# Optimization experiments

Measured on AMD Instinct MI355X. Metric: run time of the kernel, lower is better.

## Reference

```python
import math
import jax
import jax.numpy as jnp
from jax import lax

D_MODEL = 1024
BATCH = 32
SEQ = 2048
DEPTH = 4

GRID_W = 64
CTX_LEN = 256
N_MIXERS = 4
EPS = 1e-6
ROPE_THETA = 10000.0
Q_BLOCK = 128
NEG_INF = -1e30

MLA_HEADS = 16
MLA_NOPE = 64
MLA_ROPE = 32
MLA_QK = MLA_NOPE + MLA_ROPE
MLA_V = 64
MLA_Q_LORA = 384
MLA_KV_LORA = 256

S5_GROUP = 16
S5_GROUPS = D_MODEL // S5_GROUP
S5_STATE = 64
S5_DT_MIN = 1e-3
S5_DT_MAX = 1e-1

NA_HEADS = 16
NA_HEAD_DIM = D_MODEL // NA_HEADS
NA_WIN_H = 8
NA_WIN_W = 16

GQA_HEADS = 8
GQA_KV_HEADS = 2
GQA_HEAD_DIM = D_MODEL // GQA_HEADS

FFN_HIDDEN = -(-(8 * D_MODEL) // (3 * 256)) * 256


def rmsnorm(x, g):
    xf = x.astype(jnp.float32)
    y = xf * lax.rsqrt(jnp.mean(xf * xf, axis=-1, keepdims=True) + EPS)
    return (y * g.astype(jnp.float32)).astype(x.dtype)


def modulate(x, g, shift, scale):
    return rmsnorm(x, g) * (1 + scale) + shift


def ada_terms(cvec, w, b):
    m = jax.nn.silu(cvec) @ w + b
    return jnp.split(m[..., None, :], 6, axis=-1)


def swiglu(h, w_in, w_out):
    a, b = jnp.split(h @ w_in, 2, axis=-1)
    return (jax.nn.silu(a) * b) @ w_out


def axial_rope_tables(n_tokens, rot_dim):
    t = jnp.arange(n_tokens, dtype=jnp.int32)
    axis_dim = rot_dim // 2
    inv_freq = ROPE_THETA ** (-jnp.arange(0, axis_dim, 2, dtype=jnp.float32) / axis_dim)

    def table(pos):
        ang = pos.astype(jnp.float32)[:, None] * inv_freq[None, :]
        return jnp.cos(ang), jnp.sin(ang)

    return table(t // GRID_W), table(t % GRID_W)


def rotate_pairs(x, cos, sin):
    d2 = x.shape[-1] // 2
    x1, x2 = x[..., :d2], x[..., d2:]
    c, s = cos[:, None, :], sin[:, None, :]
    return jnp.concatenate([x1 * c - x2 * s, x1 * s + x2 * c], axis=-1).astype(x.dtype)


def apply_axial_rope(x, tables):
    (cos_r, sin_r), (cos_c, sin_c) = tables
    half = x.shape[-1] // 2
    return jnp.concatenate([rotate_pairs(x[..., :half], cos_r, sin_r),
                            rotate_pairs(x[..., half:], cos_c, sin_c)], axis=-1)


def ctx_attention(q, k, v):
    B, C, H, dk = q.shape
    Hk = k.shape[2]
    qg = q.reshape(B, C, Hk, H // Hk, dk)
    s = jnp.einsum('bqkgd,bnkd->bkgqn', qg, k).astype(jnp.float32) * (dk ** -0.5)
    p = jax.nn.softmax(s, axis=-1).astype(v.dtype)
    o = jnp.einsum('bkgqn,bnkd->bqkgd', p, v)
    return o.reshape(B, C, H, v.shape[-1])


def latent_attention(q, kc, vc, kl, vl):
    B, S, H, dk = q.shape
    Hk = kl.shape[2]
    G = H // Hk
    dv = vl.shape[-1]
    k = jnp.concatenate([kc, kl], axis=1)
    v = jnp.concatenate([vc, vl], axis=1)
    nb = S // Q_BLOCK
    qb = q.reshape(B, nb, Q_BLOCK, Hk, G, dk).transpose(1, 0, 2, 3, 4, 5)
    scale = dk ** -0.5

    def one_block(qi):
        s = jnp.einsum('bqkgd,bnkd->bkgqn', qi, k).astype(jnp.float32) * scale
        p = jax.nn.softmax(s, axis=-1).astype(v.dtype)
        return jnp.einsum('bkgqn,bnkd->bqkgd', p, v)

    o = lax.map(one_block, qb)
    return o.transpose(1, 0, 2, 3, 4, 5).reshape(B, S, H, dv)


def qk_normed_qkv(h, w_qkv, n_q, n_kv, dh, g_qn, g_kn, tables, need_q):
    B, L, _ = h.shape
    q_cols = n_q * dh
    if need_q:
        z = h @ w_qkv
        q = rmsnorm(z[..., :q_cols].reshape(B, L, n_q, dh), g_qn)
        kv = z[..., q_cols:]
    else:
        q = None
        kv = h @ w_qkv[:, q_cols:]
    k = rmsnorm(kv[..., :n_kv * dh].reshape(B, L, n_kv, dh), g_kn)
    v = kv[..., n_kv * dh:].reshape(B, L, n_kv, dh)
    if tables is not None:
        k = apply_axial_rope(k, tables)
        if need_q:
            q = apply_axial_rope(q, tables)
    return q, k, v


def mla_queries(h, w_in, g_q, w_uq, g_qn, tables):
    B, L, _ = h.shape
    cq = rmsnorm(h @ w_in[:, :MLA_Q_LORA], g_q)
    q = rmsnorm((cq @ w_uq).reshape(B, L, MLA_HEADS, MLA_QK), g_qn)
    if tables is not None:
        q = jnp.concatenate([q[..., :MLA_NOPE], apply_axial_rope(q[..., MLA_NOPE:], tables)], axis=-1)
    return q


def mla_keys_values(h, w_in, g_kv, w_ukv, g_kn, tables):
    B, L, _ = h.shape
    z = h @ w_in[:, MLA_Q_LORA:]
    ckv = rmsnorm(z[..., :MLA_KV_LORA], g_kv)
    k_rope = jnp.broadcast_to(z[..., None, MLA_KV_LORA:], (B, L, MLA_HEADS, MLA_ROPE))
    kv = (ckv @ w_ukv).reshape(B, L, MLA_HEADS, MLA_NOPE + MLA_V)
    k = rmsnorm(jnp.concatenate([kv[..., :MLA_NOPE], k_rope], axis=-1), g_kn)
    if tables is not None:
        k = jnp.concatenate([k[..., :MLA_NOPE], apply_axial_rope(k[..., MLA_NOPE:], tables)], axis=-1)
    return k, kv[..., MLA_NOPE:]


def mla_mixer(hc, hl, w_in, g_q, g_kv, w_uq, w_ukv, g_qn, g_kn, w_o, tables, ctx_out):
    B, S, _ = hl.shape
    kc, vc = mla_keys_values(hc, w_in, g_kv, w_ukv, g_kn, None)
    kl, vl = mla_keys_values(hl, w_in, g_kv, w_ukv, g_kn, tables)
    ql = mla_queries(hl, w_in, g_q, w_uq, g_qn, tables)
    yl = latent_attention(ql, kc, vc, kl, vl).reshape(B, S, MLA_HEADS * MLA_V) @ w_o
    yc = None
    if ctx_out:
        qc = mla_queries(hc, w_in, g_q, w_uq, g_qn, None)
        yc = ctx_attention(qc, kc, vc).reshape(B, hc.shape[1], MLA_HEADS * MLA_V) @ w_o
    return yc, yl


def s5_discretise(a_re, a_im, log_dt, b_re, b_im):
    f32 = jnp.float32
    a_re, a_im = a_re.astype(f32), a_im.astype(f32)
    b_re, b_im = b_re.astype(f32), b_im.astype(f32)
    dt = jnp.exp(log_dt.astype(f32))[:, None]
    mag = jnp.exp(dt * a_re)
    ab_re = mag * jnp.cos(dt * a_im)
    ab_im = mag * jnp.sin(dt * a_im)
    den = a_re * a_re + a_im * a_im
    nr = ab_re - 1.0
    f_re = (nr * a_re + ab_im * a_im) / den
    f_im = (ab_im * a_re - nr * a_im) / den
    bb_re = f_re[..., None] * b_re - f_im[..., None] * b_im
    bb_im = f_re[..., None] * b_im + f_im[..., None] * b_re
    return ab_re, ab_im, bb_re, bb_im


def complex_affine_combine(e1, e2):
    a1r, a1i, b1r, b1i = e1
    a2r, a2i, b2r, b2i = e2
    return (a2r * a1r - a2i * a1i, a2r * a1i + a2i * a1r,
            a2r * b1r - a2i * b1i + b2r, a2r * b1i + a2i * b1r + b2i)


def s5_scan(ab_re, ab_im, bu_re, bu_im, reverse):
    L = bu_re.shape[1]
    a_re = jnp.broadcast_to(ab_re, (1, L) + ab_re.shape)
    a_im = jnp.broadcast_to(ab_im, (1, L) + ab_im.shape)
    _, _, h_re, h_im = lax.associative_scan(complex_affine_combine, (a_re, a_im, bu_re, bu_im),
                                            reverse=reverse, axis=1)
    return h_re, h_im


def s5_drive(u, bb_re, bb_im):
    return (jnp.einsum('blgc,gpc->blgp', u, bb_re), jnp.einsum('blgc,gpc->blgp', u, bb_im))


def s5_readout(h_re, h_im, c_re, c_im):
    return jnp.einsum('blgp,gcp->blgc', h_re, c_re) - jnp.einsum('blgp,gcp->blgc', h_im, c_im)


def s5_glu(y, w_glu):
    g = jax.nn.gelu(y)
    a, b = jnp.split(g @ w_glu, 2, axis=-1)
    return a * jax.nn.sigmoid(b)


def s5_mixer(hc, hl, a_re, a_im, log_dt, b_re, b_im, c_re, c_im, d_skip, w_glu, ctx_out):
    f32 = jnp.float32
    B, S, D = hl.shape
    C = hc.shape[1]
    uc = hc.astype(f32).reshape(B, C, S5_GROUPS, S5_GROUP)
    ul = hl.astype(f32).reshape(B, S, S5_GROUPS, S5_GROUP)
    yl = d_skip.astype(f32) * hl.astype(f32)
    yc = d_skip.astype(f32) * hc.astype(f32) if ctx_out else None
    for direction in range(2):
        reverse = direction == 1
        ab_re, ab_im, bb_re, bb_im = s5_discretise(a_re[direction], a_im[direction], log_dt[direction],
                                                   b_re[direction], b_im[direction])
        cr, ci = c_re[direction].astype(f32), c_im[direction].astype(f32)
        bc_re, bc_im = s5_drive(uc, bb_re, bb_im)
        sc_re, sc_im = s5_scan(ab_re, ab_im, bc_re, bc_im, reverse)
        edge_c = 0 if reverse else C - 1
        h0_re, h0_im = sc_re[:, edge_c], sc_im[:, edge_c]
        bl_re, bl_im = s5_drive(ul, bb_re, bb_im)
        edge_l = S - 1 if reverse else 0
        bl_re = bl_re.at[:, edge_l].add(ab_re * h0_re - ab_im * h0_im)
        bl_im = bl_im.at[:, edge_l].add(ab_re * h0_im + ab_im * h0_re)
        sl_re, sl_im = s5_scan(ab_re, ab_im, bl_re, bl_im, reverse)
        yl = yl + s5_readout(sl_re, sl_im, cr, ci).reshape(B, S, D)
        if ctx_out:
            yc = yc + s5_readout(sc_re, sc_im, cr, ci).reshape(B, C, D)
    out_l = s5_glu(yl.astype(hl.dtype), w_glu)
    out_c = s5_glu(yc.astype(hc.dtype), w_glu) if ctx_out else None
    return out_c, out_l


def na_mixer(hc, hl, w_qkv, g_qn, g_kn, rpb, w_o, ctx_out):
    B, S, _ = hl.shape
    rows = S // GRID_W
    kh = min(NA_WIN_H, rows)
    qc, kc, vc = qk_normed_qkv(hc, w_qkv, NA_HEADS, NA_HEADS, NA_HEAD_DIM, g_qn, g_kn, None, ctx_out)
    ql, kl, vl = qk_normed_qkv(hl, w_qkv, NA_HEADS, NA_HEADS, NA_HEAD_DIM, g_qn, g_kn, None, True)
    grid = (B, rows, GRID_W, NA_HEADS, NA_HEAD_DIM)
    q_grid, k_grid, v_grid = ql.reshape(grid), kl.reshape(grid), vl.reshape(grid)
    j = jnp.arange(GRID_W)
    col_start = jnp.clip(j - NA_WIN_W // 2, 0, GRID_W - NA_WIN_W)
    col_ok = (j[None, :] >= col_start[:, None]) & (j[None, :] < col_start[:, None] + NA_WIN_W)
    col_idx = jnp.clip(j[None, :] - j[:, None] + NA_WIN_W - 1, 0, 2 * NA_WIN_W - 2)
    key_ok = jnp.broadcast_to(col_ok[:, None, :], (GRID_W, kh, GRID_W)).reshape(GRID_W, kh * GRID_W)
# ... rest of the reference not shown
```

## Files before the change

### kernel.hip

```cpp
#include <hip/hip_runtime.h>
#include <hip/hip_cooperative_groups.h>
#include <cstdio>
#include <cstring>
namespace cg = cooperative_groups;

#define DI __device__ __forceinline__
#define LAS __attribute__((address_space(3)))
typedef unsigned short bf16_t;
typedef short bf16x8 __attribute__((ext_vector_type(8)));
typedef short s16x4 __attribute__((ext_vector_type(4)));
typedef float f32x4 __attribute__((ext_vector_type(4)));
typedef float f32x16 __attribute__((ext_vector_type(16)));
typedef unsigned u32x4 __attribute__((ext_vector_type(4)));
typedef unsigned u32x2 __attribute__((ext_vector_type(2)));
typedef __bf16 bf2_t __attribute__((ext_vector_type(2)));
typedef float f2_t __attribute__((ext_vector_type(2)));

constexpr int NB = 32, SEQ = 2048, CTXL = 256, TT = 2304, NR = NB * TT, DM = 1024, FH = 2816;
constexpr float EPS = 1e-6f, LOG2E = 1.4426950408889634f, L2_10000 = 13.287712379549449f;
constexpr int LDS_BYTES = 133120 + 64 + 8192;

enum { I_X, I_C, I_CTX, I_CCTX, I_ADAW, I_ADAB, I_NMIX, I_NFFN, I_FWIN, I_FWOUT,
       I_MWIN, I_MGQ, I_MGKV, I_MWUQ, I_MWUKV, I_MGQN, I_MGKN, I_MWO,
       I_SARE, I_SAIM, I_SLDT, I_SBRE, I_SBIM, I_SCRE, I_SCIM, I_SD, I_SWGLU,
// ... 712 lines not shown
        const float* sc = sh + 1024;
        f32x4 a[4];
        a[0] = *(const f32x4*)(src + lane * 8); a[1] = *(const f32x4*)(src + lane * 8 + 4);
        a[2] = *(const f32x4*)(src + 512 + lane * 8); a[3] = *(const f32x4*)(src + 512 + lane * 8 + 4);
        float ss = 0.f;
#pragma unroll
        for (int i = 0; i < 4; ++i)
#pragma unroll
            for (int j = 0; j < 4; ++j) ss += a[i][j] * a[i][j];
        ss = wsum(ss);
        const float r = rsqrtf(ss * (1.f / 1024.f) + EPS);
        if (copy) {
            float* dst = (t < CTXL ? ctx_out : lat_out) + ro;
            *(f32x4*)(dst + lane * 8) = a[0]; *(f32x4*)(dst + lane * 8 + 4) = a[1];
            *(f32x4*)(dst + 512 + lane * 8) = a[2]; *(f32x4*)(dst + 512 + lane * 8 + 4) = a[3];
        }
#pragma unroll
        for (int hf = 0; hf < 2; ++hf) {
            const int c0 = hf * 512 + lane * 8;
            float y[8];
#pragma unroll
            for (int q = 0; q < 2; ++q) {
                const f32x4 gv = *(const f32x4*)(g + c0 + q * 4), sv = *(const f32x4*)(sc + c0 + q * 4), hv = *(const f32x4*)(sh + c0 + q * 4);
#pragma unroll
                for (int j = 0; j < 4; ++j) y[q * 4 + j] = a[hf * 2 + q][j] * r * gv[j] * (1.f + sv[j]) + hv[j];
            }
            *(u32x4*)(H + ((size_t)row << 10) + c0) = pack8(y);
        }
    }
}

DI void mla_rope8(float* v, int sub, int s) {
    const float pos = (float)((sub < 2) ? (s >> 6) : (s & 63));
    const bool isx2 = sub & 1;
#pragma unroll
    for (int i = 0; i < 8; ++i) {
        const float other = __shfl_xor(v[i], 1);
        const float ang = pos * fexp2(-(float)i * (L2_10000 / 8.f));
        const float c = __cosf(ang), sn = __sinf(ang);
        v[i] = isx2 ? (other * sn + v[i] * c) : (v[i] * c - other * sn);
    }
}

DI void mla_r2(bf16_t* QB, bf16_t* KV, const bf16_t* Z, const float* gqn, const float* gkn) {
    const int TIDX = otid(); const int BIDX = obid(); (void)TIDX; (void)BIDX;
    const int wave = TIDX >> 6, lane = TIDX & 63, hd = lane >> 2, sub = lane & 3;
    for (int row = BIDX * 8 + wave; row < NR; row += gridDim.x * 8) {
        const int b = row / TT, t = row - b * TT; const bool latent = t >= CTXL; const int s = t - CTXL;
        const bf16_t* z = Z + (size_t)row * 768;
        bf16_t* qp = QB + (size_t)row * 1536 + hd * 96;
        bf16_t* kp = KV + (size_t)row * 2560 + hd * 160;
        unsigned zq[3];
#pragma unroll
        for (int i = 0; i < 3; ++i) zq[i] = *(const unsigned*)(z + lane * 6 + 2 * i);
        const u32x2 zk = *(const u32x2*)(z + 384 + lane * 4);
        const u32x4 q0 = *(const u32x4*)(qp + sub * 16), q1 = *(const u32x4*)(qp + sub * 16 + 8), q2 = *(const u32x4*)(qp + 64 + sub * 8);
        const u32x4 k0 = *(const u32x4*)(kp + sub * 16), k1 = *(const u32x4*)(kp + sub * 16 + 8);
        const u32x4 v0 = *(const u32x4*)(kp + 64 + sub * 16), v1 = *(const u32x4*)(kp + 64 + sub * 16 + 8);
        const u32x4 k2 = *(const u32x4*)(z + 640 + sub * 8);
        asm volatile("s_waitcnt vmcnt(0)" ::: "memory");
        float sq0 = 0.f, sk0 = 0.f;
#pragma unroll
        for (int i = 0; i < 3; ++i) { const float a0 = bf_lo(zq[i]), a1 = bf_hi(zq[i]); sq0 += a0 * a0 + a1 * a1; }
        { const float a0 = bf_lo(zk[0]), a1 = bf_hi(zk[0]), a2 = bf_lo(zk[1]), a3 = bf_hi(zk[1]); sk0 = a0 * a0 + a1 * a1 + a2 * a2 + a3 * a3; }
        sq0 = wsum(sq0); sk0 = wsum(sk0);
        const float rq0 = rsqrtf(sq0 * (1.f / 384.f) + EPS), rk0 = rsqrtf(sk0 * (1.f / 256.f) + EPS);
        float qn[16], qr[8], kn[16], kr[8], vv[16];
        unpack8(q0, qn); unpack8(q1, qn + 8); unpack8(q2, qr);
        unpack8(k0, kn); unpack8(k1, kn + 8); unpack8(k2, kr);
        unpack8(v0, vv); unpack8(v1, vv + 8);
#pragma unroll
        for (int i = 0; i < 16; ++i) { qn[i] *= rq0; kn[i] *= rk0; vv[i] *= rk0; }
#pragma unroll
        for (int i = 0; i < 8; ++i) qr[i] *= rq0;
        float sq = 0.f, sk = 0.f;
#pragma unroll
        for (int i = 0; i < 16; ++i) { sq += qn[i] * qn[i]; sk += kn[i] * kn[i]; }
#pragma unroll
        for (int i = 0; i < 8; ++i) { sq += qr[i] * qr[i]; sk += kr[i] * kr[i]; }
        sq += __shfl_xor(sq, 1); sq += __shfl_xor(sq, 2);
        sk += __shfl_xor(sk, 1); sk += __shfl_xor(sk, 2);
        const float rq = rsqrtf(sq * (1.f / 96.f) + EPS), rk = rsqrtf(sk * (1.f / 96.f) + EPS);
#pragma unroll
        for (int i = 0; i < 16; ++i) { qn[i] *= rq * gqn[sub * 16 + i]; kn[i] *= rk * gkn[sub * 16 + i]; }
#pragma unroll
        for (int i = 0; i < 8; ++i) { qr[i] *= rq * gqn[64 + sub * 8 + i]; kr[i] *= rk * gkn[64 + sub * 8 + i]; }
        if (latent) { mla_rope8(qr, sub, s); mla_rope8(kr, sub, s); }
        *(u32x4*)(qp + sub * 16) = pack8(qn); *(u32x4*)(qp + sub * 16 + 8) = pack8(qn + 8); *(u32x4*)(qp + 64 + sub * 8) = pack8(qr);
        *(u32x4*)(kp + sub * 16) = pack8(kn); *(u32x4*)(kp + sub * 16 + 8) = pack8(kn + 8); *(u32x4*)(kp + 64 + sub * 8) = pack8(kr);
        *(u32x4*)(kp + 96 + sub * 16) = pack8(vv); *(u32x4*)(kp + 96 + sub * 16 + 8) = pack8(vv + 8);
    }
}

template <int HD, int LPH, int ROPE>
DI void headnorm_phase(bf16_t* X, int stride, int nq, int koff, int nk, const float* gq, const float* gk) {
    const int TIDX = otid(); const int BIDX = obid(); (void)TIDX; (void)BIDX;
    const int wave = TIDX >> 6, lane = TIDX & 63, sub = lane % LPH, hl = lane / LPH;
    const int rstep = gridDim.x * 8;
    for (int row = BIDX * 8 + wave; row < NR; row += 2 * rstep) {
        u32x4 u[2][2][2];
#pragma unroll
        for (int rr = 0; rr < 2; ++rr)
#pragma unroll
            for (int pass = 0; pass < 2; ++pass) {
                const int r2 = row + rr * rstep;
                const bool act = (r2 < NR) && (hl < (pass ? nk : nq));
                const bf16_t* ptr = X + (size_t)r2 * stride + (pass ? koff : 0) + hl * HD + sub * 16;
                u[rr][pass][0] = (u32x4){0, 0, 0, 0}; u[rr][pass][1] = (u32x4){0, 0, 0, 0};
                if (act) { u[rr][pass][0] = *(const u32x4*)ptr; u[rr][pass][1] = *(const u32x4*)(ptr + 8); }
            }
        asm volatile("s_waitcnt vmcnt(0)" ::: "memory");
#pragma unroll
        for (int rr = 0; rr < 2; ++rr) {
            const int r2 = row + rr * rstep;
            const int b = r2 / TT, t = r2 - b * TT; const bool latent = t >= CTXL; const int s = t - CTXL;
#pragma unroll
            for (int pass = 0; pass < 2; ++pass) {
                const bool act = (r2 < NR) && (hl < (pass ? nk : nq));
                const float* g = pass ? gk : gq;
                bf16_t* ptr = X + (size_t)r2 * stride + (pass ? koff : 0) + hl * HD + sub * 16;
                float v[16]; unpack8(u[rr][pass][0], v); unpack8(u[rr][pass][1], v + 8);
                float ss = 0.f;
#pragma unroll
                for (int i = 0; i < 16; ++i) ss += v[i] * v[i];
#pragma unroll
                for (int o = 1; o < LPH; o <<= 1) ss += __shfl_xor(ss, o);
                const float rr_ = rsqrtf(ss * (1.f / HD) + EPS);
#pragma unroll
                for (int i = 0; i < 16; ++i) v[i] *= rr_ * g[sub * 16 + i];
                if (ROPE) {
                    if (latent) {
                        const int axis = sub >> 2; const bool isx2 = (sub >> 1) & 1;
                        const float pos = (float)(axis ? (s & 63) : (s >> 6));
#pragma unroll
                        for (int i = 0; i < 16; ++i) {
                            const float other = __shfl_xor(v[i], 2);
                            const int fi = (sub & 1) * 16 + i;
                            const float ang = pos * fexp2(-(float)fi * (L2_10000 / 32.f));
                            const float c = __cosf(ang), sn = __sinf(ang);
                            v[i] = isx2 ? (other * sn + v[i] * c) : (v[i] * c - other * sn);
                        }
                    }
                }
                if (act) { *(u32x4*)ptr = pack8(v); *(u32x4*)(ptr + 8) = pack8(v + 8); }
            }
        }
    }
}

struct AttnArgs { const bf16_t* Q; const bf16_t* K; const bf16_t* V; bf16_t* O; int qs, qh, ks, kh, vs, vh, nheads, gshift, ctx_out; const float* rpb; float sc; };

template <int DK, int DV, int NA>
DI void attn_phase(LAS unsigned char* lds, const AttnArgs a) {
    const int TIDX = otid(); const int BIDX = obid(); (void)TIDX; (void)BIDX;
    constexpr int KROW = DK * 2 + 16, VROW = DV * 2 + 16;
    constexpr int KBUF = 64 * KROW, VBUF = 64 * VROW;
    constexpr int OFFK = 0, OFFV = 2 * KBUF, OFFR = OFFV + 2 * VBUF;
    constexpr int KCH = DK / 8, VCH = DV / 8, NKC = 64 * KCH, NVC = 64 * VCH;
    constexpr int KPT = (NKC + 511) / 512, VPT = (NVC + 511) / 512;
    constexpr int NK0 = DK / 16, NQG = NK0 / 2;
    const int tid = TIDX, wave = __builtin_amdgcn_readfirstlane(tid >> 6), lane = tid & 63, r = lane & 31, hh = lane >> 5;
    const int i16 = lane & 15, tq = i16 >> 2, tp = i16 & 3, blk = (lane >> 4) & 1;
    const int nlat = NB * a.nheads * 8, ntot = nlat + (a.ctx_out ? NB * a.nheads : 0);
    LAS float* rpbL = (LAS float*)(lds + OFFR);
    for (int item = BIDX; item < ntot; item += gridDim.x) {
        int b, h, qb = 0; const bool isctx = item >= nlat;
        if (!isctx) { const int R = item >> 8, u = item & 255; const int qp = (R * 8 + (u & 7)) * 4 + (u >> 6); qb = (u >> 3) & 7; h = qp % a.nheads; b = qp / a.nheads; }
        else { const int bh = item - nlat; h = bh % a.nheads; b = bh / a.nheads; }
        const int hk = h >> a.gshift;
        const size_t rb = (size_t)b * TT;
        const bf16_t* Kb = a.K + hk * a.kh; const bf16_t* Vb = a.V + hk * a.vh;
        int ntiles = isctx ? 4 : 36, rlo = 0, wi = 0, wr0 = 0, c0 = 0;
        if (NA) {
            if (!isctx) { const int i0 = qb * 4; rlo = clampi(i0 - 4, 0, 24); const int rhi = clampi(i0 - 1, 0, 24) + 8; ntiles = 4 + rhi - rlo;
                wi = i0 + (wave >> 1); wr0 = clampi(wi - 4, 0, 24); c0 = (wave & 1) * 32; }
            if (tid < 465) rpbL[64 + tid] = a.rpb[h * 465 + tid] * LOG2E;
        }
        const size_t qrow = rb + (isctx ? 0 : 256 + qb * 256) + wave * 32 + r;
        bf16x8 qf[DK / 16];
#pragma unroll
        for (int k0 = 0; k0 < DK / 16; ++k0) qf[k0] = *(const bf16x8*)(a.Q + qrow * a.qs + h * a.qh + k0 * 16 + hh * 8);
        u32x4 sreg[KPT > VPT ? KPT : VPT];
#define ATT_TILE_ROW(j) ((NA && (j) >= 4) ? rb + 256 + (size_t)(rlo + (j) - 4) * 64 : rb + (size_t)(j) * 64)
#define ATT_GLOADK(j) do { const size_t _tr = ATT_TILE_ROW(j); \
        _Pragma("unroll") for (int _i = 0; _i < KPT; ++_i) { const int _c = tid + _i * 512; if (_c < NKC) { const int _row = _c / KCH, _cc = _c - _row * KCH; sreg[_i] = *(const u32x4*)(Kb + (_tr + _row) * a.ks + _cc * 8); } } } while (0)
#define ATT_GLOADV(j) do { const size_t _tr = ATT_TILE_ROW(j); \
        _Pragma("unroll") for (int _i = 0; _i < VPT; ++_i) { const int _c = tid + _i * 512; if (_c < NVC) { const int _row = _c / VCH, _cc = _c - _row * VCH; sreg[_i] = *(const u32x4*)(Vb + (_tr + _row) * a.vs + _cc * 8); } } } while (0)
#define ATT_LSTOREK(buf) do { \
        _Pragma("unroll") for (int _i = 0; _i < KPT; ++_i) { const int _c = tid + _i * 512; if (_c < NKC) { const int _row = _c / KCH, _cc = _c - _row * KCH; *(LAS u32x4*)(lds + OFFK + (buf) * KBUF + _row * KROW + _cc * 16) = sreg[_i]; } } } while (0)
#define ATT_LSTOREV(buf) do { \
        _Pragma("unroll") for (int _i = 0; _i < VPT; ++_i) { const int _c = tid + _i * 512; if (_c < NVC) { const int _row = _c / VCH, _cc = _c - _row * VCH; *(LAS u32x4*)(lds + OFFV + (buf) * VBUF + _row * VROW + _cc * 16) = sreg[_i]; } } } while (0)
#define ATT_KFRAG(buf, idx) (*(const LAS bf16x8*)(lds + OFFK + (buf) * KBUF + (((idx) / NK0) * 32 + r) * KROW + ((idx) % NK0) * 32 + hh * 16))
#define ATT_QK(dst, buf) do { \
        _Pragma("unroll") for (int _x = 0; _x < 2 * NK0; ++_x) { const bf16x8 kf = ATT_KFRAG(buf, _x); \
            dst[_x / NK0] = __builtin_amdgcn_mfma_f32_32x32x16_bf16(kf, qf[_x % NK0], (_x % NK0) == 0 ? zero16 : dst[_x / NK0], 0, 0, 0); } } while (0)
#define ATT_ACTIVE(j) (!(NA && (j) >= 4) || ((rlo + (j) - 4 >= wr0) && (rlo + (j) - 4 < wr0 + 8)))
#define ATT_TILE(j, S, SN) do { \
        if ((j) + 1 < ntiles) ATT_GLOADV((j) + 1); \
        if (ATT_ACTIVE(j)) { \
            const int nb = ((j) + 1) & 1; \
            const LAS unsigned char* Vt = lds + OFFV + ((j) & 1) * VBUF; \
            bf16x8 kfr[2][NQG]; \
            _Pragma("unroll") for (int q = 0; q < NQG; ++q) kfr[0][q] = ATT_KFRAG(nb, q); \
            float mx = m_run; \
            if (NA && (j) >= 4) { \
                const int kr = rlo + (j) - 4; \
                const int ri = kr - wi + 7, qj = c0 + r, cs = clampi(qj - 8, 0, 48); \
                const LAS float* bp = rpbL + 64 + ri * 31 + (4 * hh - qj + 15); \
                const int vb = 4 * hh - cs; \
                _Pragma("unroll") for (int kb = 0; kb < 2; ++kb) \
                    _Pragma("unroll") for (int i = 0; i < 16; ++i) { \
                        const int ci = kb * 32 + (i & 3) + 8 * (i >> 2); \
                        const bool valid = (unsigned)(vb + ci) < 16u; \
                        const float x = valid ? __builtin_fmaf(S[kb][i], a.sc, bp[ci]) : -1e30f; \
                        S[kb][i] = x; mx = fmaxf(mx, x); } \
                mx = fmaxf(mx, __shfl_xor(mx, 32)); \
            } else { \
                float mr = -1e30f; \
                _Pragma("unroll") for (int kb = 0; kb < 2; ++kb) \
                    _Pragma("unroll") for (int i = 0; i < 16; ++i) mr = fmaxf(mr, S[kb][i]); \
                mr = fmaxf(mr, __shfl_xor(mr, 32)); \
                mx = fmaxf(mx, mr * a.sc); \
            } \
            if (__any(mx > m_run + 8.f)) {     \
                const float alpha = fexp2(m_run - mx); \
                lsum *= alpha; \
                _Pragma("unroll") for (int d = 0; d < DV / 32; ++d) \
                    _Pragma("unroll") for (int i = 0; i < 16; ++i) o[d][i] *= alpha; \
                m_run = mx; \
            } \
            mx = m_run; \
            __builtin_amdgcn_sched_barrier(0); \
            _Pragma("unroll") for (int grp = 0; grp < 4; ++grp) { \
                const int kb = grp >> 1, st = grp & 1; \
                if (grp < 3) { _Pragma("unroll") for (int q = 0; q < NQG; ++q) kfr[(grp + 1) & 1][q] = ATT_KFRAG(nb, (grp + 1) * NQG + q); } \
                bf16x8 vf[DV / 32]; \
                _Pragma("unroll") for (int d = 0; d < DV / 32; ++d) { \
                    const LAS unsigned char* ad = Vt + (kb * 32 + 16 * st + 4 * hh + tq) * VROW + (d * 32 + 16 * blk + 4 * tp) * 2; \
                    const s16x4 lo = __builtin_amdgcn_ds_read_tr16_b64_v4i16((LAS s16x4*)ad); \
                    const s16x4 hi = __builtin_amdgcn_ds_read_tr16_b64_v4i16((LAS s16x4*)(ad + 8 * VROW)); \
                    vf[d] = __builtin_shufflevector(lo, hi, 0, 1, 2, 3, 4, 5, 6, 7); } \
                _Pragma("unroll") for (int q = 0; q < NQG; ++q) { const int idx = grp * NQG + q; \
                    SN[idx / NK0] = __builtin_amdgcn_mfma_f32_32x32x16_bf16(kfr[grp & 1][q], qf[idx % NK0], (idx % NK0) == 0 ? zero16 : SN[idx / NK0], 0, 0, 0); } \
                __builtin_amdgcn_sched_barrier(0); \
                float pp[8]; \
                _Pragma("unroll") for (int i = 0; i < 8; ++i) { \
                    pp[i] = (NA && (j) >= 4) ? fexp2(S[kb][8 * st + i] - mx) : fexp2(__builtin_fmaf(S[kb][8 * st + i], a.sc, -mx)); lsum += pp[i]; } \
                const bf16x8 pf = __builtin_bit_cast(bf16x8, pack8(pp)); \
                __builtin_amdgcn_sched_barrier(0); \
                _Pragma("unroll") for (int d = 0; d < DV / 32; ++d) o[d] = __builtin_amdgcn_mfma_f32_32x32x16_bf16(vf[d], pf, o[d], 0, 0, 0); \
                __builtin_amdgcn_sched_barrier(0); \
                if (grp == 1) { \
                    if ((j) + 1 < ntiles) ATT_LSTOREV(((j) + 1) & 1); \
                    if ((j) + 2 < ntiles) ATT_GLOADK((j) + 2); \
                    __builtin_amdgcn_sched_barrier(0); \
                } \
            } \
        } else { \
            ATT_QK(SN, ((j) + 1) & 1); \
            if ((j) + 1 < ntiles) ATT_LSTOREV(((j) + 1) & 1); \
            if ((j) + 2 < ntiles) ATT_GLOADK((j) + 2); \
        } \
        if ((j) + 2 < ntiles) ATT_LSTOREK((j) & 1); \
        __syncthreads(); } while (0)
        ATT_GLOADK(0); ATT_LSTOREK(0); ATT_GLOADV(0); ATT_LSTOREV(0);
        ATT_GLOADK(1); ATT_LSTOREK(1);
        __syncthreads();
        f32x16 o[DV / 32];
#pragma unroll
        for (int d = 0; d < DV / 32; ++d)
#pragma unroll
            for (int i = 0; i < 16; ++i) o[d][i] = 0.f;
        f32x16 zero16;
#pragma unroll
        for (int i = 0; i < 16; ++i) zero16[i] = 0.f;
        float m_run = -1e30f, lsum = 0.f;
        f32x16 s[2], sn[2];
        ATT_QK(s, 0);
        __syncthreads();
        for (int j = 0; j < ntiles; j += 2) {
            ATT_TILE(j, s, sn);
            if (j + 1 < ntiles) ATT_TILE(j + 1, sn, s);
        }
        lsum += __shfl_xor(lsum, 32);
        const float inv = frcp(lsum);
        bf16_t* orow = a.O + (qrow << 10) + h * DV;
#pragma unroll
        for (int d = 0; d < DV / 32; ++d)
#pragma unroll
            for (int g = 0; g < 4; ++g)
                *(u32x2*)(orow + d * 32 + 8 * g + 4 * hh) = (u32x2){pk_bf16(o[d][4 * g] * inv, o[d][4 * g + 1] * inv), pk_bf16(o[d][4 * g + 2] * inv, o[d][4 * g + 3] * inv)};
#undef ATT_TILE_ROW
#undef ATT_GLOADK
#undef ATT_GLOADV
#undef ATT_LSTOREK
#undef ATT_LSTOREV
#undef ATT_KFRAG
#undef ATT_QK
#undef ATT_ACTIVE
#undef ATT_TILE
    }
}

DI void s5_scan_phase(LAS unsigned char* lds, const Params& p, bf16_t* H, bf16_t* YF) {
    const int TIDX = otid(); const int BIDX = obid(); (void)TIDX; (void)BIDX;
    const int wave = __builtin_amdgcn_readfirstlane(TIDX >> 6), lane = TIDX & 63;
    LAS float* BU = (LAS float*)(lds + wave * 14592);
    LAS bf16_t* Hh = (LAS bf16_t*)(lds + wave * 14592 + 10240);
    const int l15 = lane & 15, l4 = lane >> 4;
    for (int item = BIDX * 8 + wave; item < NB * 64; item += gridDim.x * 8) {
        const int g = item & 63, b = item >> 6;
        const float dsk = p.in[I_SD][g * 16 + l15];
        for (int dir = 0; dir < 2; ++dir) {
            const int pg = dir * 64 + g;
            const float dt = __expf(p.in[I_SLDT][pg]);
            const float* are = p.in[I_SARE] + pg * 64; const float* aim = p.in[I_SAIM] + pg * 64;
            float abr, abi;
            { const float ar = are[lane], ai = aim[lane]; const float mag = __expf(dt * ar); abr = mag * __cosf(dt * ai); abi = mag * __sinf(dt * ai); }
            bf16x8 bfr[8], cfr[4];
#pragma unroll
            for (int nt = 0; nt < 8; ++nt) {
                const int st = (nt & 3) * 16 + l15;
                const float ar = are[st], ai = aim[st]; const float mag = __expf(dt * ar);
                const float er = mag * __cosf(dt * ai), ei = mag * __sinf(dt * ai);
                const float den = ar * ar + ai * ai, nr = er - 1.f;
                const float fre = (nr * ar + ei * ai) / den, fim = (ei * ar - nr * ai) / den;
                float bb[8];
#pragma unroll
                for (int j = 0; j < 8; ++j) bb[j] = 0.f;
                if (lane < 32) {
                    const float* br = p.in[I_SBRE] + ((size_t)pg * 64 + st) * 16 + l4 * 8; const float* bi = p.in[I_SBIM] + ((size_t)pg * 64 + st) * 16 + l4 * 8;
#pragma unroll
                    for (int j = 0; j < 8; ++j) bb[j] = (nt < 4) ? (fre * br[j] - fim * bi[j]) : (fre * bi[j] + fim * br[j]);
                }
                bfr[nt] = __builtin_bit_cast(bf16x8, pack8(bb));
            }
#pragma unroll
            for (int kk = 0; kk < 4; ++kk) {
                const int st0 = kk * 16 + l4 * 4;
                const f32x4 cr4 = *(const f32x4*)(p.in[I_SCRE] + ((size_t)pg * 16 + l15) * 64 + st0);
                const f32x4 ci4 = *(const f32x4*)(p.in[I_SCIM] + ((size_t)pg * 16 + l15) * 64 + st0);
                float cc[8];
#pragma unroll
                for (int j = 0; j < 4; ++j) { cc[2 * j] = cr4[j]; cc[2 * j + 1] = -ci4[j]; }
                cfr[kk] = __builtin_bit_cast(bf16x8, pack8(cc));
            }
            float hr = 0.f, hi = 0.f;
#define S5_TB(j) (dir ? ((j) < 16 ? 16 * (15 - (j)) : 256 + 16 * (143 - (j))) : 16 * (j))
            bf16x8 ufn = (bf16x8){0, 0, 0, 0, 0, 0, 0, 0};
            if (lane < 32) ufn = *(const bf16x8*)(H + (((size_t)b * TT + S5_TB(0) + l15) << 10) + g * 16 + l4 * 8);
            for (int j = 0; j < 144; ++j) {
                const int tb = S5_TB(j);
                const size_t row0 = (size_t)b * TT + tb;
                const bf16x8 uf = ufn;
                if (lane < 32 && j + 1 < 144) ufn = *(const bf16x8*)(H + (((size_t)b * TT + S5_TB(j + 1) + l15) << 10) + g * 16 + l4 * 8);
                float yfv[4], uv[4];
                if (dir) {
#pragma unroll
                    for (int i = 0; i < 4; ++i) {
                        const size_t o = ((row0 + l4 * 4 + i) << 10) + g * 16 + l15;
                        yfv[i] = __uint_as_float(((unsigned)YF[o]) << 16); uv[i] = __uint_as_float(((unsigned)H[o]) << 16);
                    }
                }
#pragma unroll
                for (int nt = 0; nt < 8; ++nt) {
                    const f32x4 acc = __builtin_amdgcn_mfma_f32_16x16x32_bf16(uf, bfr[nt], (f32x4){0.f, 0.f, 0.f, 0.f}, 0, 0, 0);
                    *(LAS f32x4*)(BU + (nt * 16 + l15) * 20 + l4 * 4) = acc;
                }
                float bur[16], bui[16];
#pragma unroll
                for (int q = 0; q < 4; ++q) {
                    const f32x4 r4 = *(const LAS f32x4*)(BU + lane * 20 + q * 4), i4 = *(const LAS f32x4*)(BU + (64 + lane) * 20 + q * 4);
#pragma unroll
                    for (int e = 0; e < 4; ++e) { bur[q * 4 + e] = r4[e]; bui[q * 4 + e] = i4[e]; }
                }
                if (dir) {
#pragma unroll
                    for (int tt = 15; tt >= 0; --tt) {
                        const float nhr = abr * hr - abi * hi + bur[tt], nhi = abr * hi + abi * hr + bui[tt];
                        hr = nhr; hi = nhi;
                        *(LAS unsigned*)(Hh + tt * 136 + 2 * lane) = pk_bf16(hr, hi);
                    }
                } else {
#pragma unroll
                    for (int tt = 0; tt < 16; ++tt) {
                        const float nhr = abr * hr - abi * hi + bur[tt], nhi = abr * hi + abi * hr + bui[tt];
                        hr = nhr; hi = nhi;
                        *(LAS unsigned*)(Hh + tt * 136 + 2 * lane) = pk_bf16(hr, hi);
                    }
                }
                f32x4 ya = (f32x4){0.f, 0.f, 0.f, 0.f};
#pragma unroll
                for (int kk = 0; kk < 4; ++kk) {
                    const bf16x8 af = *(const LAS bf16x8*)(Hh + l15 * 136 + kk * 32 + l4 * 8);
                    ya = __builtin_amdgcn_mfma_f32_16x16x32_bf16(af, cfr[kk], ya, 0, 0, 0);
                }
                if (dir == 0) {
#pragma unroll
                    for (int i = 0; i < 4; ++i) YF[((row0 + l4 * 4 + i) << 10) + g * 16 + l15] = (bf16_t)(pk_bf16(ya[i], 0.f) & 0xffffu);
                } else {
#pragma unroll
                    for (int i = 0; i < 4; ++i) {
                        const size_t o = ((row0 + l4 * 4 + i) << 10) + g * 16 + l15;
                        const float y = gelu_tanh(dsk * uv[i] + yfv[i] + ya[i]);
                        H[o] = (bf16_t)(pk_bf16(y, 0.f) & 0xffffu);
                    }
                }
            }
        }
    }
}

#define XB_TMO      128
#define XB_XCNT(j)  (256  + 64 * (j))
#define XB_XSUB(j)  (1280 + 64 * (j))
#define XB_XGEN(j)  (2304 + 64 * (j))
#define XB_TOP      3328
#define XB_TOPGEN   3392
#define XCD_BAR_WORDS 3456
#define XB_SPIN_CAP (1u << 18)
DI unsigned xb_ld(unsigned* p)              { return __hip_atomic_load(p, __ATOMIC_RELAXED, __HIP_MEMORY_SCOPE_AGENT); }
DI unsigned xb_add(unsigned* p, unsigned v) { return __hip_atomic_fetch_add(p, v, __ATOMIC_RELAXED, __HIP_MEMORY_SCOPE_AGENT); }
DI unsigned xb_xcc_id() { return (unsigned)__builtin_amdgcn_s_getreg((3 << 11) | 20) & 0xFu; }
#define XB_SPIN(cond, bar) do { unsigned _sp = 0; while (cond) { __builtin_amdgcn_s_sleep(1); \
    if ((++_sp & 255u) == 0u) { if (xb_ld(&(bar)[XB_TMO])) break; if (_sp > XB_SPIN_CAP) { atomicAdd(&(bar)[XB_TMO], 1u); break; } } } } while (0)
struct XcdBarrier { unsigned* bar; unsigned x; volatile LAS unsigned* st; };
DI XcdBarrier xcd_barrier_post(unsigned* bar, volatile LAS unsigned* st) {
    XcdBarrier b; b.bar = bar; b.x = xb_xcc_id(); b.st = st;
    if (threadIdx.x == 0) (void)xb_add(&bar[XB_XCNT(b.x)], 1u);
    return b;
}
DI void xcd_barrier_complete(unsigned* bar, unsigned x, unsigned& nloc, unsigned& nx) {
    const unsigned G = gridDim.x * gridDim.y * gridDim.z;
    unsigned sum, cnt, mine, sp = 0u;
    for (;;) {
        sum = 0u; cnt = 0u; mine = 0u;
#pragma unroll
        for (unsigned j = 0; j < 16; ++j) { const unsigned c = xb_ld(&bar[XB_XCNT(j)]); sum += c; cnt += (c > 0u) ? 1u : 0u; mine = (j == x) ? c : mine; }
        if (sum == G) break;
        __builtin_amdgcn_s_sleep(1);
        if ((++sp & 255u) == 0u) { if (xb_ld(&bar[XB_TMO])) break; if (sp > XB_SPIN_CAP) { atomicAdd(&bar[XB_TMO], 1u); break; } }
    }
    nloc = mine > 0u ? mine : 1u; nx = cnt > 0u ? cnt : 1u;
}
DI void xcd_barrier(const XcdBarrier& b) {
    asm volatile("s_waitcnt vmcnt(0)" ::: "memory");
    __syncthreads();
    if (threadIdx.x == 0) {
        unsigned* bar = b.bar;
        __builtin_amdgcn_s_waitcnt(0);
        unsigned nloc = b.st[0], nx = b.st[1];
        if (nloc == 0u) { xcd_barrier_complete(bar, b.x, nloc, nx); b.st[0] = nloc; b.st[1] = nx; }
        const unsigned old = xb_add(&bar[XB_XSUB(b.x)], 1u);
        const unsigned gen = old / nloc;
        if (old + 1u == (gen + 1u) * nloc) {
            __builtin_amdgcn_fence(__ATOMIC_RELEASE, "agent");
            asm volatile("s_waitcnt vmcnt(0)" ::: "memory");
            const unsigned og = xb_add(&bar[XB_TOP], 1u);
            const unsigned tg = og / nx;
            if (og + 1u == (tg + 1u) * nx) xb_add(&bar[XB_TOPGEN], 1u);
            else XB_SPIN(xb_ld(&bar[XB_TOPGEN]) == tg, bar);
            __builtin_amdgcn_fence(__ATOMIC_ACQUIRE, "agent");
            xb_add(&bar[XB_XGEN(b.x)], 1u);
            asm volatile("s_waitcnt vmcnt(0)" ::: "memory");
        } else {
            XB_SPIN(xb_ld(&bar[XB_XGEN(b.x)]) == gen, bar);
            __builtin_amdgcn_fence(__ATOMIC_ACQUIRE, "agent");
            asm volatile("s_waitcnt vmcnt(0)" ::: "memory");
        }
    }
    __syncthreads();
}

__global__ void __launch_bounds__(512, 2) mega(const Params p) {
    extern __shared__ __attribute__((aligned(16))) unsigned char shm[];
    LAS unsigned char* lds = (LAS unsigned char*)shm;
    cg::grid_group grid = cg::this_grid();
    LAS unsigned* xbst = (LAS unsigned*)(lds + 133120);
    if (threadIdx.x < 4) xbst[threadIdx.x] = 0u;
    __syncthreads();
    const XcdBarrier xb = xcd_barrier_post((unsigned*)(p.ws + OFF_BAR), (volatile LAS unsigned*)xbst);
    unsigned char* ws = p.ws;
    float* ADA = (float*)(ws + OFF_ADA);
    float* XC = (float*)(ws + OFF_XC);
    bf16_t* HB = (bf16_t*)(ws + OFF_HB);
    float* LAT = p.out;
    int pid = 0;
#define PH_BEGIN if (pid >= p.ph_lo && pid < p.ph_hi) {
#define PH_END if (pid + 1 < p.ph_hi) { if (pid == 0) grid.sync(); else xcd_barrier(xb); } } ++pid;

    PH_BEGIN
    {
        phase0(lds, p, ADA, (unsigned*)(ws + OFF_BAR + 14336));
    }
    PH_END

    for (int layer = 0; layer < 4; ++layer) {
        const float* ada = ADA + (size_t)layer * 33 * 6144;
        const int last = layer == 3;
        PH_BEGIN
        norm_phase(layer == 0 ? p.in[I_X] : LAT, layer == 0 ? p.in[I_CTX] : XC, LAT, XC, false, p.in[I_NMIX] + layer * 1024, ada, 0, HB, false, layer == 0 ? (float*)(ws + OFF_SSQ) : nullptr);
        PH_END
        if (layer == 0) {
            bf16_t* Z = (bf16_t*)(ws + OFF_Z); bf16_t* KV = (bf16_t*)(ws + OFF_KV); bf16_t* QB = (bf16_t*)(ws + OFF_QB);
            float* SSQ = (float*)(ws + OFF_SSQ); LAS float* XX = (LAS float*)(lds + 133120 + 64);
            PH_BEGIN
            run_gemm(lds, HB, 1024, (const bf16_t*)(ws + OFF_WMI), 768, 1024, 0, pg8::EpiMlaZ{Z, SSQ});
            PH_END
            PH_BEGIN
            run_gemm(lds, Z, 768, (const bf16_t*)(ws + OFF_WUQ), 2048, 384, 0, pg8::EpiMlaQ{QB, SSQ, p.in[I_MGQN], XX});
            run_gemm(lds, Z + 384, 768, (const bf16_t*)(ws + OFF_WUKV), 2048, 256, 0, pg8::EpiMlaKV{KV, SSQ, Z, p.in[I_MGKN], XX});
            PH_END
            PH_BEGIN
            attn_phase<96, 64, 0>(lds, AttnArgs{QB, KV, KV + 96, HB, 1536, 96, 2560, 160, 2560, 160, 16, 0, 1, nullptr, 0.10206207261596575f * LOG2E});
            PH_END
            PH_BEGIN
            run_gemm(lds, HB, 1024, (const bf16_t*)(ws + OFF_WMO), 1024, 1024, 0, pg8::EpiRes{LAT, XC, ada, 2, p.in[I_X], p.in[I_CTX]});
            PH_END
        } else if (layer == 1) {
            bf16_t* YF = (bf16_t*)(ws + OFF_BIG);
            PH_BEGIN
            s5_scan_phase(lds, p, HB, YF);
            PH_END
            PH_BEGIN
            run_gemm(lds, HB, 1024, (const bf16_t*)(ws + OFF_WGLU), 2048, 1024, 0, pg8::EpiGluRes{LAT, XC, ada, 2});
            PH_END
        } else if (layer == 2) {
            bf16_t* QKV = (bf16_t*)(ws + OFF_BIG);
            PH_BEGIN
            run_gemm(lds, HB, 1024, (const bf16_t*)(ws + OFF_WNQ), 3072, 1024, 0, pg8::EpiStoreHN64{QKV, 3072, p.in[I_NGQN], p.in[I_NGKN], (LAS float*)(lds + 133120 + 64)});
            PH_END
            PH_BEGIN
            attn_phase<64, 64, 1>(lds, AttnArgs{QKV, QKV + 1024, QKV + 2048, HB, 3072, 64, 3072, 64, 3072, 64, 16, 0, 1, p.in[I_NRPB], 0.125f * LOG2E});
            PH_END
            PH_BEGIN
            run_gemm(lds, HB, 1024, (const bf16_t*)(ws + OFF_WNO), 1024, 1024, 0, pg8::EpiRes{LAT, XC, ada, 2, LAT, XC});
            PH_END
        } else {
            bf16_t* QKV = (bf16_t*)(ws + OFF_BIG);
            PH_BEGIN
            run_gemm(lds, HB, 1024, (const bf16_t*)(ws + OFF_WGQ), 1536, 1024, 0, pg8::EpiStoreHN128{QKV, 1536, p.in[I_GGQN], p.in[I_GGKN], (LAS float*)(lds + 133120 + 64)});
            PH_END
            PH_BEGIN
            attn_phase<128, 128, 0>(lds, AttnArgs{QKV, QKV + 1024, QKV + 1280, HB, 1536, 128, 1536, 128, 1536, 128, 8, 2, 0, nullptr, 0.08838834764831845f * LOG2E});
            PH_END
            PH_BEGIN
            run_gemm(lds, HB, 1024, (const bf16_t*)(ws + OFF_WGO), 1024, 1024, 1, pg8::EpiRes{LAT, XC, ada, 2, LAT, XC});
            PH_END
        }
        bf16_t* ACT = (bf16_t*)(ws + OFF_BIG);
        PH_BEGIN
        norm_phase(LAT, XC, LAT, XC, false, p.in[I_NFFN] + layer * 1024, ada, 3, HB, last);
        PH_END
        PH_BEGIN
        run_gemm(lds, HB, 1024, (const bf16_t*)(ws + OFF_WFI + layer * SZ_WFI), 5632, 1024, last, pg8::EpiSwiglu{ACT, FH});
        PH_END
        PH_BEGIN
        run_gemm(lds, ACT, 2816, (const bf16_t*)(ws + OFF_WFO + layer * SZ_WFO), 1024, 2816, last, pg8::EpiRes{LAT, XC, ada, 5, LAT, XC});
        PH_END
    }
}

extern "C" void kernel_launch(void* const* d_in, const int* in_sizes, int n_in, void* d_out, int out_size, void* d_ws, size_t ws_size, hipStream_t stream) {
    static int grid_blocks = 0;
    if (!grid_blocks) {
        hipFuncSetAttribute((const void*)mega, hipFuncAttributeMaxDynamicSharedMemorySize, LDS_BYTES);
        int dev = 0, cus = 0, per_cu = 0;
        hipGetDevice(&dev);
        hipDeviceGetAttribute(&cus, hipDeviceAttributeMultiprocessorCount, dev);
        hipOccupancyMaxActiveBlocksPerMultiprocessor(&per_cu, mega, 512, LDS_BYTES);
        if (per_cu < 1) per_cu = 1;
        grid_blocks = cus * 1;
    }
    if (ws_size < WS_NEED) fprintf(stderr, "workspace too small: %zu < %zu\n", ws_size, (size_t)WS_NEED);
    Params p; memset(&p, 0, sizeof(p));
    for (int i = 0; i < N_IN; ++i) p.in[i] = (const float*)d_in[i];
    p.out = (float*)d_out; p.ws = (unsigned char*)d_ws; p.ph_lo = 0; p.ph_hi = 1000;
    hipMemsetAsync((unsigned char*)d_ws + OFF_BAR, 0, 16384, stream);
    void* args[] = {&p};
    hipError_t e = hipLaunchCooperativeKernel((const void*)mega, dim3(grid_blocks), dim3(512), args, LDS_BYTES, stream);
    if (e != hipSuccess) fprintf(stderr, "cooperative launch failed: %s (grid %d)\n", hipGetErrorString(e), grid_blocks);
}
```

Before: 11.70 ms.

## Replace GQA attention phase with specialized pipelined 32x32 MFMA flash-attention body

Adds a dedicated GQA attention routine for 128-dim heads. It uses 32x32x16 bf16 MFMA and double-buffered K/V tiles in LDS (K swizzled, V read through the transposed ds_read_b64_tr_b16). The QK^T of the next tile is interleaved with the softmax and PV of the current one. Rescaling is lazy: the running max is only updated when it grows past a threshold. It runs only the latent query blocks against all context plus latent keys, replacing the generic attn_phase template. The aim is better MFMA utilization and latency hiding in this phase, at the cost of much more hand-scheduled code and strict assumptions about sequence tiling.

```diff
diff --git a/kernel.hip b/kernel.hip
--- a/kernel.hip
+++ b/kernel.hip
@@ -1038,6 +1038,154 @@
     }
 }
 
+namespace ad {
+constexpr int D = 128, NW = 8, QBLK = 32, KVBLK = 64;
+constexpr float SCALE = 0.088388347648318440f, THR = 8.f;
+constexpr int LDQ = 1536, LDK = 1536, LDO = 1024;
+constexpr size_t SHM_V = KVBLK * D * 2, SHM_K = KVBLK * D * 2;
+typedef float f32x8 __attribute__((ext_vector_type(8)));
+#define AD_KSWZ(row, colB) ((row) * 256 + ((colB) ^ (((row) & 7) << 4)))
+#define AD_SBAR() __builtin_amdgcn_sched_barrier(0)
+DI int crow(int r, int hi) { return (r & 3) + 8 * (r >> 2) + 4 * hi; }
+DI unsigned cvtpk(float lo, float hi) { unsigned r; asm volatile("v_cvt_pk_bf16_f32 %0, %1, %2" : "=v"(r) : "v"(lo), "v"(hi)); return r; }
+DI bf16x8 ld8(const bf16_t* p) { return *reinterpret_cast<const bf16x8*>(p); }
+DI void partialSM(f32x16& p0, f32x16& p1, float& m_reg, float& mn, float& alpha) {
+  constexpr float C = SCALE * 1.4426950408889634f;
+  float pmax = p0[0];
+#pragma unroll
+  for (int r = 1; r < 16; ++r) pmax = fmaxf(pmax, p0[r]);
+#pragma unroll
+  for (int r = 0; r < 16; ++r) pmax = fmaxf(pmax, p1[r]);
+  { auto rr = __builtin_amdgcn_permlane32_swap(__float_as_uint(pmax), __float_as_uint(pmax), false, false);
+    pmax = fmaxf(__uint_as_float(rr[0]), __uint_as_float(rr[1])); }
+  if (__builtin_expect(__all(pmax - m_reg <= THR / SCALE), 1)) { mn = m_reg; alpha = 1.f; }
+  else { mn = fmaxf(m_reg, pmax); alpha = __builtin_amdgcn_exp2f((m_reg - mn) * C); m_reg = mn; }
+  float mnC = -mn * C;
+#pragma unroll
+  for (int r = 0; r < 16; ++r) p0[r] = fmaf(p0[r], C, mnC);
+#pragma unroll
+  for (int r = 0; r < 16; ++r) p1[r] = fmaf(p1[r], C, mnC);
+#pragma unroll
+  for (int r = 0; r < 16; ++r) p0[r] = __builtin_amdgcn_exp2f(p0[r]);
+}
+DI void finishSM(f32x16& p0, f32x16& p1, float alpha, float& l_reg, bf16x8& pa0, bf16x8& pa1, bf16x8& pa2, bf16x8& pa3) {
+#pragma unroll
+  for (int r = 0; r < 16; ++r) p1[r] = __builtin_amdgcn_exp2f(p1[r]);
+  float ps = 0;
+#pragma unroll
+  for (int r = 0; r < 16; ++r) ps += p0[r];
+#pragma unroll
+  for (int r = 0; r < 16; ++r) ps += p1[r];
+  { auto rr = __builtin_amdgcn_permlane32_swap(__float_as_uint(ps), __float_as_uint(ps), false, false);
+    ps = __uint_as_float(rr[0]) + __uint_as_float(rr[1]); }
+  l_reg = l_reg * alpha + ps;
+#define AD_PK4(P, BASE, OUT) do { unsigned a0 = cvtpk(P[BASE + 0], P[BASE + 1]), a1 = cvtpk(P[BASE + 2], P[BASE + 3]);   \
+    unsigned b0 = cvtpk(P[BASE + 4], P[BASE + 5]), b1 = cvtpk(P[BASE + 6], P[BASE + 7]);                              \
+    auto r0 = __builtin_amdgcn_permlane32_swap(a0, b0, false, false); auto r1 = __builtin_amdgcn_permlane32_swap(a1, b1, false, false); \
+    u32x4 w = {r0[0], r1[0], r0[1], r1[1]}; OUT = *reinterpret_cast<bf16x8*>(&w); } while (0)
+  AD_PK4(p0, 0, pa0); AD_PK4(p0, 8, pa1); AD_PK4(p1, 0, pa2); AD_PK4(p1, 8, pa3);
+#undef AD_PK4
+}
+DI void qkt(f32x16& p0, f32x16& p1, const char* Ks, const bf16x8* qr, int r32, int hi) {
+#pragma unroll
+  for (int i = 0; i < 16; ++i) { p0[i] = 0.f; p1[i] = 0.f; }
+#pragma unroll
+  for (int d0 = 0; d0 < 8; ++d0) { int cb = (d0 * 16 + hi * 8) * 2;
+    bf16x8 b0 = *reinterpret_cast<const bf16x8*>(Ks + AD_KSWZ(r32, cb));
+    bf16x8 b1 = *reinterpret_cast<const bf16x8*>(Ks + AD_KSWZ(32 + r32, cb));
+    p0 = __builtin_amdgcn_mfma_f32_32x32x16_bf16(b0, qr[d0], p0, 0, 0, 0);
+    p1 = __builtin_amdgcn_mfma_f32_32x32x16_bf16(b1, qr[d0], p1, 0, 0, 0); }
+}
+DI int v_st(int k, int c) { const int kk = (k & ~0xC) | ((k & 4) << 1) | ((k & 8) >> 1); return ((kk >> 3) * 4 + (c >> 5)) * 512 + ((kk & 7) * 32 + (c & 31)) * 2; }
+DI int v_rd_base(int lane) { return ((lane & 3) << 3) | (((lane >> 2) & 3) << 6) | (((lane >> 4) & 1) << 5) | (((lane >> 5) & 1) << 8); }
+constexpr int v_rd_off(int d0, int ks, int half) { return d0 * 512 + ks * 4096 + half * 2048; }
+template <int OFF> DI s16x4 tr_read(int vb) { s16x4 r; asm volatile("ds_read_b64_tr_b16 %0, %1 offset:%2" : "=&v"(r) : "v"(vb), "i"(OFF) : "memory"); return r; }
+template <int D0> DI void pv_one(f32x16& od, int vb, bf16x8 pa0, bf16x8 pa1, bf16x8 pa2, bf16x8 pa3) {
+  const s16x4 l0 = tr_read<v_rd_off(D0, 0, 0)>(vb), h0 = tr_read<v_rd_off(D0, 0, 1)>(vb), l1 = tr_read<v_rd_off(D0, 1, 0)>(vb), h1 = tr_read<v_rd_off(D0, 1, 1)>(vb);
+  const s16x4 l2 = tr_read<v_rd_off(D0, 2, 0)>(vb), h2 = tr_read<v_rd_off(D0, 2, 1)>(vb), l3 = tr_read<v_rd_off(D0, 3, 0)>(vb), h3 = tr_read<v_rd_off(D0, 3, 1)>(vb);
+  asm volatile("s_waitcnt lgkmcnt(0)" ::: "memory"); AD_SBAR();
+#define AD_PK(L, H) (bf16x8){L[0], L[1], L[2], L[3], H[0], H[1], H[2], H[3]}
+  od = __builtin_amdgcn_mfma_f32_32x32x16_bf16(pa0, AD_PK(l0, h0), od, 0, 0, 0);
+  od = __builtin_amdgcn_mfma_f32_32x32x16_bf16(pa1, AD_PK(l1, h1), od, 0, 0, 0);
+  od = __builtin_amdgcn_mfma_f32_32x32x16_bf16(pa2, AD_PK(l2, h2), od, 0, 0, 0);
+  od = __builtin_amdgcn_mfma_f32_32x32x16_bf16(pa3, AD_PK(l3, h3), od, 0, 0, 0);
+#undef AD_PK
+}
+DI void pv_d0(f32x16* o, int vb, bf16x8 pa0, bf16x8 pa1, bf16x8 pa2, bf16x8 pa3) {
+  pv_one<0>(o[0], vb, pa0, pa1, pa2, pa3); pv_one<1>(o[1], vb, pa0, pa1, pa2, pa3); pv_one<2>(o[2], vb, pa0, pa1, pa2, pa3); pv_one<3>(o[3], vb, pa0, pa1, pa2, pa3);
+}
+DI void body(int tid, const bf16_t* __restrict__ Qb, const bf16_t* __restrict__ Kh, bf16_t* __restrict__ Ob, int seq, char* lds) {
+  const int wid = tid >> 6, lane = tid & 63, r32 = lane & 31, hi = lane >> 5;
+  char* V_lds = lds; char* K_lds = lds + 2 * SHM_V;
+  float* ws = (float*)(lds + 2 * SHM_V + 2 * SHM_K) + wid * 64; float* li_l = ws; float* al_l = ws + 32;
+  float m_reg = -1e30f, l_reg = 0; f32x16 o[4]; bf16x8 qr[8];
+#pragma unroll
+  for (int d = 0; d < 4; ++d)
+#pragma unroll
+    for (int i = 0; i < 16; ++i) o[d][i] = 0.f;
+  const bf16_t* Qw = Qb + (long)(wid * QBLK + r32) * LDQ + hi * 8;
+#pragma unroll
+  for (int d0 = 0; d0 < 8; ++d0) qr[d0] = ld8(Qw + d0 * 16);
+  const int sr = tid >> 4, sc = (tid & 15) * 8, vst0 = v_st(sr, sc), vst1 = v_st(32 + sr, sc);
+  const int vb0 = (int)(uintptr_t)V_lds + v_rd_base(lane);
+  struct { bf16x8 vs0, vs1, ks0, ks1; } sr_[2];
+  const bf16_t* kp = Kh + (long)sr * LDK + sc;
+#define AD_SLOAD(i, k0) do { const bf16_t* _p = kp; asm volatile("" : "+v"(_p)); sr_[i].ks0 = ld8(_p); sr_[i].vs0 = ld8(_p + 256); \
+    sr_[i].ks1 = ld8(_p + 32 * LDK); sr_[i].vs1 = ld8(_p + 32 * LDK + 256); kp += KVBLK * LDK; } while (0)
+#define AD_SWRITE(b, i) do { *(bf16x8*)(V_lds + (b) * SHM_V + vst0) = sr_[i].vs0; *(bf16x8*)(V_lds + (b) * SHM_V + vst1) = sr_[i].vs1; int kc = sc * 2; \
+    *(bf16x8*)(K_lds + (b) * SHM_K + AD_KSWZ(sr, kc)) = sr_[i].ks0; *(bf16x8*)(K_lds + (b) * SHM_K + AD_KSWZ(32 + sr, kc)) = sr_[i].ks1; } while (0)
+#define AD_SWAIT() asm volatile("s_waitcnt vmcnt(4)" ::: "memory")
+#define AD_RESC(a) do { if (__any((a) < 1.f)) { if (hi == 0) al_l[r32] = (a); asm volatile("s_waitcnt lgkmcnt(0)" ::: "memory"); \
+    _Pragma("unroll") for (int d = 0; d < 4; ++d) _Pragma("unroll") for (int r = 0; r < 16; ++r) o[d][r] *= al_l[crow(r, hi)]; } } while (0)
+  f32x16 pA0, pA1, pB0, pB1; float mnA, mnB, alA, alB; bf16x8 pa0, pa1, pa2, pa3; const int NT = seq / KVBLK;
+  AD_SLOAD(0, 0); asm volatile("s_waitcnt vmcnt(0)" ::: "memory"); AD_SWRITE(0, 0); __syncthreads();
+  qkt(pA0, pA1, K_lds, qr, r32, hi); partialSM(pA0, pA1, m_reg, mnA, alA);
+  AD_SLOAD(1, KVBLK); if (2 < NT) AD_SLOAD(0, 2 * KVBLK);
+  AD_SWAIT(); AD_SWRITE(1, 1); __syncthreads();
+  for (int j = 1; j + 1 < NT; j += 2) {
+    AD_SBAR(); qkt(pB0, pB1, K_lds + SHM_K, qr, r32, hi);
+    finishSM(pA0, pA1, alA, l_reg, pa0, pa1, pa2, pa3); AD_SBAR();
+    AD_SLOAD(1, (j + 2) * KVBLK); AD_SBAR();
+    pv_d0(o, vb0, pa0, pa1, pa2, pa3); partialSM(pB0, pB1, m_reg, mnB, alB);
+    __syncthreads(); AD_SWAIT(); AD_SWRITE(0, 0);
+    AD_RESC(alB); __syncthreads();
+    AD_SBAR(); qkt(pA0, pA1, K_lds, qr, r32, hi);
+    finishSM(pB0, pB1, alB, l_reg, pa0, pa1, pa2, pa3); AD_SBAR();
+    if (j + 3 < NT) AD_SLOAD(0, (j + 3) * KVBLK); AD_SBAR();
+    pv_d0(o, vb0 + (int)SHM_V, pa0, pa1, pa2, pa3); partialSM(pA0, pA1, m_reg, mnA, alA);
+    __syncthreads(); AD_SWAIT(); AD_SWRITE(1, 1);
+    AD_RESC(alA); __syncthreads();
+  }
+  AD_SBAR(); qkt(pB0, pB1, K_lds + SHM_K, qr, r32, hi);
+  finishSM(pA0, pA1, alA, l_reg, pa0, pa1, pa2, pa3); AD_SBAR();
+  pv_d0(o, vb0, pa0, pa1, pa2, pa3); partialSM(pB0, pB1, m_reg, mnB, alB);
+  __syncthreads(); AD_RESC(alB);
+  finishSM(pB0, pB1, alB, l_reg, pa0, pa1, pa2, pa3); AD_SBAR();
+  pv_d0(o, vb0 + (int)SHM_V, pa0, pa1, pa2, pa3);
+  if (hi == 0) li_l[r32] = l_reg; asm volatile("s_waitcnt lgkmcnt(0)" ::: "memory");
+  int hi2 = hi, c2 = r32; asm volatile("" : "+v"(hi2), "+v"(c2));
+  bf16_t* Ow = Ob + (long)(wid * QBLK) * LDO + c2;
+#pragma unroll
+  for (int r = 0; r < 16; ++r) { const int orow = crow(r, hi2); const float rl = __builtin_amdgcn_rcpf(li_l[orow]);
+#pragma unroll
+    for (int d0 = 0; d0 < 4; ++d0) Ow[orow * LDO + d0 * 32] = (bf16_t)(pk_bf16(o[d0][r] * rl, 0.f) & 0xffffu); }
+#undef AD_SLOAD
+#undef AD_SWRITE
+#undef AD_SWAIT
+#undef AD_RESC
+}
+}
+
+DI void gqa_attn_phase(char* shm, const bf16_t* QKV, bf16_t* O) {
+    const int TIDX = otid(); const int BIDX = obid();
+    for (int item = BIDX; item < NB * 8 * 8; item += gridDim.x) {
+        const int R = item >> 8, u = item & 255; const int qp = (R * 8 + (u & 7)) * 4 + (u >> 6); const int qb = (u >> 3) & 7; const int h = qp & 7, b = qp >> 3;
+        const size_t rb = (size_t)b * TT, q0 = rb + 256 + (size_t)qb * 256;
+        ad::body(TIDX, QKV + q0 * 1536 + h * 128, QKV + rb * 1536 + 1024 + (h >> 2) * 128, O + q0 * 1024 + h * 128, TT, shm);
+        __syncthreads();
+    }
+}
+
 DI void s5_scan_phase(LAS unsigned char* lds, const Params& p, bf16_t* H, bf16_t* YF) {
     const int TIDX = otid(); const int BIDX = obid(); (void)TIDX; (void)BIDX;
     const int wave = __builtin_amdgcn_readfirstlane(TIDX >> 6), lane = TIDX & 63;
@@ -1278,7 +1426,7 @@
             run_gemm(lds, HB, 1024, (const bf16_t*)(ws + OFF_WGQ), 1536, 1024, 0, pg8::EpiStoreHN128{QKV, 1536, p.in[I_GGQN], p.in[I_GGKN], (LAS float*)(lds + 133120 + 64)});
             PH_END
             PH_BEGIN
-            attn_phase<128, 128, 0>(lds, AttnArgs{QKV, QKV + 1024, QKV + 1280, HB, 1536, 128, 1536, 128, 1536, 128, 8, 2, 0, nullptr, 0.08838834764831845f * LOG2E});
+            gqa_attn_phase((char*)shm, QKV, HB);
             PH_END
             PH_BEGIN
             run_gemm(lds, HB, 1024, (const bf16_t*)(ws + OFF_WGO), 1024, 1024, 1, pg8::EpiRes{LAT, XC, ada, 2, LAT, XC});
```

Measured after the change: 11.63 ms. No clear change (-0.6%).
